# Optimization experiments

Hardware: AMD Instinct MI355X
Metric: run time of the kernel (lower is better)

## Reference

```python
"""Hybrid bidirectional encoder trunk: DEPTH layers, each laid out as
  macaron half-step SwiGLU FFN -> parallel-branch token mixing (MLA + bidirectional GLA,
  merged by per-channel sigmoid gates, one output projection) -> macaron half-step SwiGLU FFN.
Every sub-layer uses sandwich RMSNorm: pre-norm on its input and post-norm on its output,
and the post-norm output is what gets added to the residual.
The same parameter arrays process two request groups:
  x_prompt (BATCH, SEQ, D_MODEL)          -> y_prompt (BATCH, SEQ, D_MODEL)
  x_sample (DEC_BATCH, DEC_SEQ, D_MODEL)  -> y_sample (DEC_BATCH, DEC_SEQ, D_MODEL)
"""
import jax, jax.numpy as jnp
from jax import lax
import numpy as np

D_MODEL = 1024
BATCH = 1
SEQ = 16384
DEPTH = 4
DEC_BATCH = 2
DEC_SEQ = 16384

MLA_HEADS = 8
NOPE_DIM = 64
ROPE_DIM = 32
QK_DIM = NOPE_DIM + ROPE_DIM
MLA_V_DIM = 64
Q_LORA = 256
KV_LORA = 128
MLA_WIDTH = MLA_HEADS * MLA_V_DIM
ROPE_THETA = 10000.0
Q_BLOCK = 128
GLA_HEADS = 4
GLA_KEY = D_MODEL // 2
GLA_VAL = D_MODEL
GLA_DK = GLA_KEY // GLA_HEADS
GLA_DV = GLA_VAL // GLA_HEADS
GATE_RANK = 16
GATE_NORM = 16.0
CHUNK = 64
D_FF = 2816
EPS = 1e-6
P_IN = Q_LORA + KV_LORA + ROPE_DIM + 2 * GLA_KEY + GLA_VAL + 2 * GATE_RANK + GLA_VAL + 2 * D_MODEL


def _rmsnorm(x, g):
    xf = x.astype(jnp.float32)
    y = xf * lax.rsqrt(jnp.mean(xf * xf, axis=-1, keepdims=True) + EPS)
    return (y * g.astype(jnp.float32)).astype(x.dtype)


def _swiglu(u, w_in, w_out):
    a, b = jnp.split(u @ w_in, 2, axis=-1)
    return (jax.nn.silu(a) * b) @ w_out


def _rope_tables(s):
    inv_freq = 1.0 / (ROPE_THETA ** (jnp.arange(0, ROPE_DIM, 2, dtype=jnp.float32) / ROPE_DIM))
    ang = jnp.arange(s, dtype=jnp.float32)[:, None] * inv_freq[None, :]
    return jnp.cos(ang)[:, None, :], jnp.sin(ang)[:, None, :]


def _rope(x, cos, sin):
    half = ROPE_DIM // 2
    c, s = cos.astype(x.dtype), sin.astype(x.dtype)
    x1, x2 = x[..., :half], x[..., half:]
    return jnp.concatenate([x1 * c - x2 * s, x2 * c + x1 * s], axis=-1)


def _mla(cq, ckv, kpe, q_norm_g, w_uq, kv_norm_g, w_ukv):
    b, s, _ = cq.shape
    cos, sin = _rope_tables(s)
    q = (_rmsnorm(cq, q_norm_g) @ w_uq).reshape(b, s, MLA_HEADS, QK_DIM)
    q = jnp.concatenate([q[..., :NOPE_DIM], _rope(q[..., NOPE_DIM:], cos, sin)], axis=-1)
    kv = (_rmsnorm(ckv, kv_norm_g) @ w_ukv).reshape(b, s, MLA_HEADS, NOPE_DIM + MLA_V_DIM)
    k_nope, v = kv[..., :NOPE_DIM], kv[..., NOPE_DIM:]
    k_pe = _rope(kpe[:, :, None, :], cos, sin)
    k = jnp.concatenate([k_nope, jnp.broadcast_to(k_pe, (b, s, MLA_HEADS, ROPE_DIM))], axis=-1)
    scale = QK_DIM ** -0.5
    nq = s // Q_BLOCK
    qb = q.reshape(b, nq, Q_BLOCK, MLA_HEADS, QK_DIM).transpose(1, 0, 2, 3, 4)

    def attend(q_blk):
        sc = jnp.einsum('bqhd,bkhd->bhqk', q_blk, k).astype(jnp.float32) * scale
        p = jax.nn.softmax(sc, axis=-1).astype(v.dtype)
        return jnp.einsum('bhqk,bkhd->bqhd', p, v)

    o = lax.map(attend, qb)
    return o.transpose(1, 0, 2, 3, 4).reshape(b, s, MLA_WIDTH)


def _gla_chunked(q, k, v, g):
    b, s, h, dk = q.shape
    dv = v.shape[-1]
    n = s // CHUNK
    to_c = lambda t: t.reshape(b, n, CHUNK, h, t.shape[-1]).transpose(0, 3, 1, 2, 4)
    q, k, v, g = to_c(q), to_c(k), to_c(v), to_c(g)
    cb = jnp.cumsum(g, axis=3)
    cb_last = cb[:, :, :, -1:, :]
    q_t = q * jnp.exp(cb)
    k_t = k * jnp.exp(-cb)
    k_s = k * jnp.exp(cb_last - cb)
    mask = jnp.tril(jnp.ones((CHUNK, CHUNK), dtype=bool))
    att = jnp.where(mask, jnp.einsum('bhncd,bhned->bhnce', q_t, k_t), 0.0)
    o_intra = jnp.einsum('bhnce,bhnev->bhncv', att, v)
    u = jnp.einsum('bhncd,bhncv->bhndv', k_s, v)
    decay = jnp.exp(cb_last[:, :, :, 0, :])

    def step(state, inp):
        d, uc = inp
        return d[..., None] * state + uc, state

    init = jnp.zeros((b, h, dk, dv), jnp.float32)
    _, s_prev = lax.scan(step, init, (jnp.moveaxis(decay, 2, 0), jnp.moveaxis(u, 2, 0)))
    s_prev = jnp.moveaxis(s_prev, 0, 2)
    o = o_intra + jnp.einsum('bhncd,bhndv->bhncv', q_t, s_prev)
    return o.transpose(0, 2, 3, 1, 4).reshape(b, s, h, dv)


def _gla(gq, gk, gv, ga, gog, wa2_f, ba_f, wa2_b, ba_b, norm_g):
    b, s, _ = gq.shape
    f32 = jnp.float32
    q = gq.reshape(b, s, GLA_HEADS, GLA_DK).astype(f32) * (GLA_DK ** -0.5)
    k = gk.reshape(b, s, GLA_HEADS, GLA_DK).astype(f32)
    v = gv.reshape(b, s, GLA_HEADS, GLA_DV).astype(f32)
    ga_f, ga_b = ga[..., :GATE_RANK], ga[..., GATE_RANK:]
    g_f = (jax.nn.log_sigmoid((ga_f @ wa2_f + ba_f).astype(f32)) / GATE_NORM).reshape(b, s, GLA_HEADS, GLA_DK)
    g_b = (jax.nn.log_sigmoid((ga_b @ wa2_b + ba_b).astype(f32)) / GATE_NORM).reshape(b, s, GLA_HEADS, GLA_DK)
    fl = lambda t: jnp.flip(t, axis=1)
    o = _gla_chunked(q, k, v, g_f) + fl(_gla_chunked(fl(q), fl(k), fl(v), fl(g_b)))
    o = _rmsnorm(o, norm_g)
    o = o * jax.nn.silu(gog.reshape(b, s, GLA_HEADS, GLA_DV).astype(f32))
    return o.reshape(b, s, GLA_VAL).astype(gq.dtype)


def _split_in(z):
    sizes = (Q_LORA, KV_LORA, ROPE_DIM, GLA_KEY, GLA_KEY, GLA_VAL, 2 * GATE_RANK, GLA_VAL, 2 * D_MODEL)
    idx = np.cumsum(sizes)[:-1].tolist()
    return jnp.split(z, idx, axis=-1)


def _trunk(x, ffn1_pre_g, ffn1_w_in, ffn1_w_out, ffn1_post_g, mix_pre_g, w_in,
           q_norm_g, w_uq, kv_norm_g, w_ukv, w_oa, gla_wa2_f, gla_ba_f, gla_wa2_b, gla_ba_b,
           gla_norm_g, w_ob, w_out, mix_post_g, ffn2_pre_g, ffn2_w_in, ffn2_w_out, ffn2_post_g):
    for l in range(DEPTH):
        x = x + 0.5 * _rmsnorm(_swiglu(_rmsnorm(x, ffn1_pre_g[l]), ffn1_w_in[l], ffn1_w_out[l]), ffn1_post_g[l])
        u = _rmsnorm(x, mix_pre_g[l])
        cq, ckv, kpe, gq, gk, gv, ga, gog, bg = _split_in(u @ w_in[l])
        o_a = _mla(cq, ckv, kpe, q_norm_g[l], w_uq[l], kv_norm_g[l], w_ukv[l]) @ w_oa[l]
        o_b = _gla(gq, gk, gv, ga, gog, gla_wa2_f[l], gla_ba_f[l], gla_wa2_b[l], gla_ba_b[l], gla_norm_g[l]) @ w_ob[l]
        gate = jax.nn.sigmoid(bg)
        merged = gate[..., :D_MODEL] * o_a + gate[..., D_MODEL:] * o_b
        x = x + _rmsnorm(merged @ w_out[l], mix_post_g[l])
        x = x + 0.5 * _rmsnorm(_swiglu(_rmsnorm(x, ffn2_pre_g[l]), ffn2_w_in[l], ffn2_w_out[l]), ffn2_post_g[l])
    return x


def setup_inputs(seed: int = 0) -> dict:
    key = jax.random.key(seed)
    ks = iter(jax.random.split(key, 32))
    nrm = lambda shape, fan_in: jax.random.normal(next(ks), shape, jnp.float32) * (fan_in ** -0.5)
    gain = lambda n: 1.0 + 0.05 * jax.random.normal(next(ks), (DEPTH, n), jnp.float32)
    bias = lambda n: 0.01 * jax.random.normal(next(ks), (DEPTH, n), jnp.float32)
    return {
        "x_prompt": jax.random.normal(next(ks), (BATCH, SEQ, D_MODEL), jnp.float32),
        "x_sample": jax.random.normal(next(ks), (DEC_BATCH, DEC_SEQ, D_MODEL), jnp.float32),
        "ffn1_pre_g": gain(D_MODEL),
        "ffn1_w_in": nrm((DEPTH, D_MODEL, 2 * D_FF), D_MODEL),
        "ffn1_w_out": nrm((DEPTH, D_FF, D_MODEL), D_FF),
        "ffn1_post_g": gain(D_MODEL),
        "mix_pre_g": gain(D_MODEL),
        "w_in": nrm((DEPTH, D_MODEL, P_IN), D_MODEL),
        "q_norm_g": gain(Q_LORA),
        "w_uq": nrm((DEPTH, Q_LORA, MLA_HEADS * QK_DIM), Q_LORA),
        "kv_norm_g": gain(KV_LORA),
        "w_ukv": nrm((DEPTH, KV_LORA, MLA_HEADS * (NOPE_DIM + MLA_V_DIM)), KV_LORA),
        "w_oa": nrm((DEPTH, MLA_WIDTH, D_MODEL), MLA_WIDTH),
        "gla_wa2_f": nrm((DEPTH, GATE_RANK, GLA_KEY), GATE_RANK),
        "gla_ba_f": bias(GLA_KEY),
        "gla_wa2_b": nrm((DEPTH, GATE_RANK, GLA_KEY), GATE_RANK),
        "gla_ba_b": bias(GLA_KEY),
        "gla_norm_g": gain(GLA_DV),
        "w_ob": nrm((DEPTH, GLA_VAL, D_MODEL), GLA_VAL),
        "w_out": nrm((DEPTH, D_MODEL, D_MODEL), D_MODEL),
        "mix_post_g": gain(D_MODEL),
        "ffn2_pre_g": gain(D_MODEL),
        "ffn2_w_in": nrm((DEPTH, D_MODEL, 2 * D_FF), D_MODEL),
        "ffn2_w_out": nrm((DEPTH, D_FF, D_MODEL), D_FF),
        "ffn2_post_g": gain(D_MODEL),
    }


def reference(x_prompt, x_sample, ffn1_pre_g, ffn1_w_in, ffn1_w_out, ffn1_post_g, mix_pre_g, w_in,
              q_norm_g, w_uq, kv_norm_g, w_ukv, w_oa, gla_wa2_f, gla_ba_f, gla_wa2_b, gla_ba_b,
              gla_norm_g, w_ob, w_out, mix_post_g, ffn2_pre_g, ffn2_w_in, ffn2_w_out, ffn2_post_g):
    y_prompt = _trunk(x_prompt, ffn1_pre_g, ffn1_w_in, ffn1_w_out, ffn1_post_g, mix_pre_g, w_in,
                      q_norm_g, w_uq, kv_norm_g, w_ukv, w_oa, gla_wa2_f, gla_ba_f, gla_wa2_b, gla_ba_b,
                      gla_norm_g, w_ob, w_out, mix_post_g, ffn2_pre_g, ffn2_w_in, ffn2_w_out, ffn2_post_g)
    y_sample = _trunk(x_sample, ffn1_pre_g, ffn1_w_in, ffn1_w_out, ffn1_post_g, mix_pre_g, w_in,
                      q_norm_g, w_uq, kv_norm_g, w_ukv, w_oa, gla_wa2_f, gla_ba_f, gla_wa2_b, gla_ba_b,
                      gla_norm_g, w_ob, w_out, mix_post_g, ffn2_pre_g, ffn2_w_in, ffn2_w_out, ffn2_post_g)
    return (y_prompt, y_sample)
```

## Files before the change

### kernel.hip

```cpp
#include <hip/hip_runtime.h>
#include <hip/hip_cooperative_groups.h>
#include <cstdio>
namespace cg = cooperative_groups;

typedef unsigned short u16;
typedef short bf16x8 __attribute__((ext_vector_type(8)));
typedef short s16x4 __attribute__((ext_vector_type(4)));
typedef float f32x16 __attribute__((ext_vector_type(16)));
typedef __bf16 bf2_t __attribute__((ext_vector_type(2)));
typedef float f2_t __attribute__((ext_vector_type(2)));
typedef unsigned u32x4 __attribute__((ext_vector_type(4)));
#define DI __device__ __forceinline__
#define MFMA(a, b, c) __builtin_amdgcn_mfma_f32_32x32x16_bf16((a), (b), (c), 0, 0, 0)

constexpr int SEQ = 16384;
constexpr int NSEQ = 3;
constexpr int MALL = SEQ * NSEQ;
constexpr int DM = 1024;
constexpr int DFF = 2816;
constexpr int NFF2 = 5632;
constexpr int PIN = 5568;
constexpr int ZLD = 5632;
constexpr int Z_CQ = 0, Z_CKV = 256, Z_KPE = 384, Z_GQ = 416, Z_GK = 928, Z_GV = 1440, Z_GA = 2464, Z_GOG = 2496, Z_BG = 3520;
constexpr float EPS = 1e-6f;
// ... 134 lines not shown
constexpr int GEMM_LDS = 2 * 128 * LROW * 2;

struct Acc { f32x16 a[4][2]; };

DI void acc_zero(Acc& c) {
#pragma unroll
  for (int i = 0; i < 4; ++i)
#pragma unroll
    for (int j = 0; j < 2; ++j)
#pragma unroll
      for (int k = 0; k < 16; ++k) c.a[i][j][k] = 0.f;
}

DI void gll16(const u16* g, char* l) {
  __builtin_amdgcn_global_load_lds((const __attribute__((address_space(1))) unsigned*)g,
                                   (__attribute__((address_space(3))) unsigned*)l, 16, 0, 0);
}
DI void gemm_kloop(const u16* __restrict__ A, int lda, const u16* __restrict__ B, int ldb, int K, u16* smem, Acc& c) {
  const int t = opaque_tid();
  const int lane = t & 63, w = t >> 6, r = lane & 31, h = lane >> 5;
  const int wm = w >> 1, wn = w & 1;
  char* lds = (char*)smem;
  const int nk = K >> 5;
  const int row0 = t >> 2, c0 = t & 3;
  const int sw0 = (c0 ^ ((row0 >> 2) & 3)) * 8;
  const u16* ga0 = A + (size_t)row0 * lda + sw0;
  const u16* gb0 = B + (size_t)row0 * ldb + sw0;
  const size_t a64 = (size_t)64 * lda, b64 = (size_t)64 * ldb;
  const int loff = t * 16;
#define GEMM_ISSUE(kt_, st_)                                         \
  do {                                                               \
    const int kk_ = ((kt_) < nk ? (kt_) : (nk - 1)) * 32;            \
    char* sp_ = lds + (st_) * 24576 + loff;                          \
    gll16(ga0 + kk_, sp_);                                           \
    gll16(ga0 + a64 + kk_, sp_ + 4096);                              \
    gll16(ga0 + 2 * a64 + kk_, sp_ + 8192);                          \
    gll16(ga0 + 3 * a64 + kk_, sp_ + 12288);                         \
    gll16(gb0 + kk_, sp_ + 16384);                                   \
    gll16(gb0 + b64 + kk_, sp_ + 20480);                             \
  } while (0)
  __syncthreads();
  GEMM_ISSUE(0, 0);
  GEMM_ISSUE(1, 1);
  const int fsw = (r >> 2) & 3;
  const int aoff = (wm * 128 + r) * 64, boff = 16384 + (wn * 64 + r) * 64;
  int scur = 0, snext = 2;
  for (int kt = 0; kt < nk; ++kt) {
    asm volatile("s_waitcnt vmcnt(6)" ::: "memory");
    __builtin_amdgcn_s_barrier();
    asm volatile("" ::: "memory");
    GEMM_ISSUE(kt + 2, snext);
    __builtin_amdgcn_sched_barrier(0);
    const char* st = lds + scur * 24576;
#pragma unroll
    for (int ks = 0; ks < 2; ++ks) {
      const int q = ((ks * 2 + h) ^ fsw) * 16;
      bf16x8 fa[4], fb[2];
#pragma unroll
      for (int i = 0; i < 4; ++i) fa[i] = *(const bf16x8*)(st + aoff + i * 2048 + q);
#pragma unroll
      for (int i = 0; i < 2; ++i) fb[i] = *(const bf16x8*)(st + boff + i * 2048 + q);
#pragma unroll
      for (int i = 0; i < 4; ++i)
#pragma unroll
        for (int j = 0; j < 2; ++j) c.a[i][j] = MFMA(fa[i], fb[j], c.a[i][j]);
    }
    __builtin_amdgcn_sched_barrier(0);
    snext = scur;
    scur = (scur == 2) ? 0 : scur + 1;
  }
  asm volatile("s_waitcnt vmcnt(0)" ::: "memory");
  __builtin_amdgcn_s_barrier();
  asm volatile("" ::: "memory");
#undef GEMM_ISSUE
}

DI void row_scales(const u16* __restrict__ base, int ld, int K, float* sc, int NR) {
  const int t = opaque_tid();
  const int row = (NR == 256) ? t : (t >> 1);
  const int part = (NR == 256) ? 0 : (t & 1);
  const int len = (NR == 256) ? K : (K / 2);
  const u16* p = base + (size_t)row * ld + part * len;
  float ss = 0.f;
  for (int i0 = 0; i0 < len / 8; i0 += 8) {
    u32x4 v[8];
#pragma unroll
    for (int i = 0; i < 8; ++i) v[i] = *(const u32x4*)(p + (i0 + i) * 8);
#pragma unroll
    for (int i = 0; i < 8; ++i)
#pragma unroll
      for (int j = 0; j < 4; ++j) { float a = bflo(v[i][j]), b = bfhi(v[i][j]); ss += a * a + b * b; }
  }
  if (NR != 256) ss += __shfl_xor(ss, 1);
  if (part == 0) sc[row] = rsqrtf(ss / (float)K + EPS);
}


template <int NI, class V, class R>
DI void epi_store(u16* smem, V val, R rowfn) {
  const int t = opaque_tid();
  const int lane = t & 63, w = t >> 6, r = lane & 31, h = lane >> 5;
  char* reg = (char*)smem + w * 18432;
#pragma unroll
  for (int mi = 0; mi < 4; ++mi)
#pragma unroll
    for (int ni = 0; ni < NI; ++ni)
#pragma unroll
      for (int i = 0; i < 16; ++i)
        *(u16*)(reg + (mi * 32 + crow(i, h)) * 144 + (ni * 32 + r) * 2) = f2bf(val(mi, ni, i));
  __builtin_amdgcn_sched_barrier(0);
  constexpr int CPR = NI * 4;
  constexpr int RPI = 64 / CPR;
  const int rr = lane / CPR, ch = lane % CPR;
#pragma unroll
  for (int k = 0; k < 128 / RPI; ++k) {
    const int row = k * RPI + rr;
    u32x4 v = *(const u32x4*)(reg + row * 144 + ch * 16);
    rowfn(row, ch * 8, v);
  }
}

DI void tile_coords(int id, int MT, int NT, int& tm, int& tn) {
  const int per = 32 * NT;
  const int sr = id / per, rem = id - sr * per;
  tn = rem >> 5;
  tm = sr * 32 + (rem & 31);
}

#define EPI_LOOP                                   \
  _Pragma("unroll") for (int mi = 0; mi < 4; ++mi) \
  _Pragma("unroll") for (int ni = 0; ni < 2; ++ni) \
  _Pragma("unroll") for (int i = (__builtin_amdgcn_sched_barrier(0), 0); i < 16; ++i)

constexpr int SMEM_BYTES = 74752;

__global__ void __launch_bounds__(256, 2) fwd_megakernel(Params p) {
  cg::grid_group grid = cg::this_grid();
  __shared__ __attribute__((aligned(16))) char smem_raw[SMEM_BYTES];
  u16* smem = (u16*)smem_raw;
  const int G = gridDim.x, bid = blockIdx.x;
  __shared__ uint4 xb_words;
  if (threadIdx.x == 0) xb_words = make_uint4(0u, 0u, 0u, 0u);
  __syncthreads();
  XcdBarrier xb = xcd_barrier_post((unsigned*)(p.ws + OFF_BAR), (volatile LAS unsigned*)&xb_words);

  char* ws = p.ws;
#define Wb ((u16*)(ws + OFF_WB))
#define ropec ((float*)(ws + OFF_ROPE))
#define ropes (((float*)(ws + OFF_ROPE)) + SEQ * 16)
#define Hb ((u16*)(ws + OFF_H))
#define Yb ((u16*)(ws + OFF_Y))
#define ACT ((u16*)(ws + OFF_ACT))
#define Z ((u16*)(ws + OFF_Z))
#define Qb ((u16*)(ws + OFF_Q))
#define KN ((u16*)(ws + OFF_KN))
#define VT ((u16*)(ws + OFF_VT))
#define KPE ((u16*)(ws + OFF_KPE))
#define OA ((u16*)(ws + OFF_OA))
#define ST ((u16*)(ws + OFF_ST))
#define DEC ((float*)(ws + OFF_DEC))
#define GC ((float*)(ws + OFF_GC))
#define OG ((u16*)(ws + OFF_OG))
#define MG ((u16*)(ws + OFF_MG))
  float* X = p.out;

  auto convert_weights = [&](int l) __attribute__((always_inline)) {
    const int t = opaque_tid();
    const int lane = t & 63, w = t >> 6, r = lane & 31, h = lane >> 5;
    const int wm = w >> 1, wn = w & 1;
    (void)lane; (void)r; (void)h; (void)wm; (void)wn;
    float* tile = (float*)smem_raw;
    for (int mat = 0; mat < 11; ++mat) {
      const float* src; int K, N; size_t dst; int map; const float* ksc = nullptr;
      switch (mat) {
// ... 194 lines not shown
#pragma unroll
            for (int rr = 0; rr < 16; ++rr) pre += gar[cc * 32 + rr] * wcol[rr];
            cb += (fminf(pre, 0.f) - __logf(1.f + __expf(-fabsf(pre)))) * (1.f / 16.f);
            gc[cc * 512] = cb;
            krow_out[cc] = f2bf(bf2f(sk[cc * 128 + d]) * __expf(tot - cb));
          }
        }
        for (int half = 0; half < 2; ++half) {
          __syncthreads();
          {
            const int cc = t & 63, part = t >> 6;
#pragma unroll
            for (int q = 0; q < 4; ++q) {
              const int cg8 = (part * 4 + q) * 8;
              uint4 v = *(const uint4*)(Z + (size_t)(t0 + cc) * ZLD + Z_GV + hd * 256 + half * 128 + cg8);
              unsigned u[4] = {v.x, v.y, v.z, v.w};
#pragma unroll
              for (int j = 0; j < 4; ++j) {
                vT[(cg8 + 2 * j) * LROW + cc] = (u16)(u[j] & 0xffffu);
                vT[(cg8 + 2 * j + 1) * LROW + cc] = (u16)(u[j] >> 16);
              }
            }
          }
          __syncthreads();
#pragma unroll
          for (int dir = 0; dir < 2; ++dir) {
            f32x16 acc[4];
#pragma unroll
            for (int j = 0; j < 4; ++j)
#pragma unroll
              for (int k = 0; k < 16; ++k) acc[j][k] = 0.f;
#pragma unroll
            for (int ks = 0; ks < 4; ++ks) {
              bf16x8 fa = *(const bf16x8*)(vT + (w * 32 + r) * LROW + ks * 16 + h * 8);
#pragma unroll
              for (int nt = 0; nt < 4; ++nt) {
                bf16x8 fb = *(const bf16x8*)(ksT + (dir * 128 + nt * 32 + r) * LROW + ks * 16 + h * 8);
                acc[nt] = MFMA(fb, fa, acc[nt]);
              }
            }
            u16* stp = ST + ((size_t)(n * 4 + hd) * 2 + dir) * 32768;
#pragma unroll
            for (int nt = 0; nt < 4; ++nt)
#pragma unroll
              for (int g4 = 0; g4 < 4; ++g4) {
                uint2 o;
                o.x = pk2(acc[nt][4 * g4 + 0], acc[nt][4 * g4 + 1]);
                o.y = pk2(acc[nt][4 * g4 + 2], acc[nt][4 * g4 + 3]);
                *(uint2*)(stp + (unsigned)((half * 128 + w * 32 + r) * 128 + nt * 32 + 8 * g4 + 4 * h)) = o;
              }
          }
        }
      }
      for (int q = bid; q < NQ; q += G) {
        const int t = opaque_tid();
        const int lane = t & 63, w = t >> 6, r = lane & 31, h = lane >> 5;
        const int wm = w >> 1, wn = w & 1;
        (void)lane; (void)r; (void)h; (void)wm; (void)wn;
        const int tm = q / 6, tn = q % 6;
        const int m0 = tm * 256, n0 = tn * 128;
        __syncthreads();
        row_scales(Z + (size_t)m0 * ZLD + Z_CQ, ZLD, 256, sc, 256);
        Acc c; acc_zero(c);
        gemm_kloop(Z + (size_t)m0 * ZLD + Z_CQ, ZLD, Wb + W_UQ + (size_t)n0 * 256, 256, 256, smem, c);
        {
          const unsigned obase = (unsigned)((m0 + wm * 128) * 768 + n0 + wn * 64);
          epi_store<2>(smem,
            [&](int mi, int ni, int i) {
              const int cb0 = n0 + wn * 64 + ni * 32;
              const bool rope = ((cb0 >> 5) % 3) == 2;
              const int rl = wm * 128 + mi * 32 + crow(i, h);
              float v = c.a[mi][ni][i] * sc[rl];
              const float pv = __shfl_xor(v, 16);
              if (rope) {
                const int row = m0 + rl;
                const float cs = ropec[row * 16 + (r & 15)], sn = ropes[row * 16 + (r & 15)];
                v = (r < 16) ? (v * cs - pv * sn) : (v * cs + pv * sn);
              }
              return v * qscale;
            },
            [&](int row, int col, u32x4 v) { *(u32x4*)(Qb + obase + (unsigned)(row * 768 + col)) = v; });
        }
      }
      for (int q = G - 1 - bid; q < NK; q += G) {
        const int t = opaque_tid();
        const int lane = t & 63, w = t >> 6, r = lane & 31, h = lane >> 5;
        const int wm = w >> 1, wn = w & 1;
        (void)lane; (void)r; (void)h; (void)wm; (void)wn;
        const int tm = q >> 2, tn = q & 3;
        const int m0 = tm * 256, n0 = tn * 128;
        __syncthreads();
        row_scales(Z + (size_t)m0 * ZLD + Z_CKV, ZLD, 128, sc, 256);
        Acc c; acc_zero(c);
        gemm_kloop(Z + (size_t)m0 * ZLD + Z_CKV, ZLD, Wb + W_KN + (size_t)n0 * 128, 128, 128, smem, c);
        {
          const unsigned obase = (unsigned)((m0 + wm * 128) * 512 + n0 + wn * 64);
          epi_store<2>(smem,
            [&](int mi, int ni, int i) { return c.a[mi][ni][i] * sc[wm * 128 + mi * 32 + crow(i, h)]; },
            [&](int row, int col, u32x4 v) { *(u32x4*)(KN + obase + (unsigned)(row * 512 + col)) = v; });
        }
      }
      for (int q = G - 1 - bid; q < NV; q += G) {
        const int t = opaque_tid();
        const int lane = t & 63, w = t >> 6, r = lane & 31, h = lane >> 5;
        const int wm = w >> 1, wn = w & 1;
        (void)lane; (void)r; (void)h; (void)wm; (void)wn;
        const int tm = q & 1, tn = q >> 1;
        const int m0 = tm * 256, n0 = tn * 128;
        __syncthreads();
        row_scales(Z + (size_t)n0 * ZLD + Z_CKV, ZLD, 128, sc, 128);
        Acc c; acc_zero(c);
        gemm_kloop(Wb + W_V + (size_t)m0 * 128, 128, Z + (size_t)n0 * ZLD + Z_CKV, ZLD, 128, smem, c);
        {
          const unsigned obase = (unsigned)((m0 + wm * 128) * SEQ + n0 + wn * 64);
          epi_store<2>(smem,
            [&](int mi, int ni, int i) { return c.a[mi][ni][i] * sc[wn * 64 + ni * 32 + r]; },
            [&](int row, int col, u32x4 v) { *(u32x4*)(VT + obase + (unsigned)(row * SEQ + col)) = v; });
        }
      }
      for (int q = G - 1 - bid; q < NPE; q += G) {
        const int t = opaque_tid();
        const int lane = t & 63, w = t >> 6, r = lane & 31, h = lane >> 5;
        const int wm = w >> 1, wn = w & 1;
        (void)lane; (void)r; (void)h; (void)wm; (void)wn;
        const int tok = q * 256 + t;
        const u16* src = Z + (size_t)tok * ZLD + Z_KPE;
        float v[32];
#pragma unroll
        for (int j = 0; j < 4; ++j) {
          uint4 u = *(const uint4*)(src + j * 8);
          unsigned uu[4] = {u.x, u.y, u.z, u.w};
#pragma unroll
          for (int k = 0; k < 4; ++k) { v[j * 8 + 2 * k] = bflo(uu[k]); v[j * 8 + 2 * k + 1] = bfhi(uu[k]); }
        }
        float o[32];
#pragma unroll
        for (int i = 0; i < 16; ++i) {
          const float cs = ropec[tok * 16 + i], sn = ropes[tok * 16 + i];
          o[i] = v[i] * cs - v[i + 16] * sn;
          o[i + 16] = v[i + 16] * cs + v[i] * sn;
        }
#pragma unroll
        for (int j = 0; j < 4; ++j) {
          uint4 u;
          u.x = pk2(o[j * 8 + 0], o[j * 8 + 1]); u.y = pk2(o[j * 8 + 2], o[j * 8 + 3]);
          u.z = pk2(o[j * 8 + 4], o[j * 8 + 5]); u.w = pk2(o[j * 8 + 6], o[j * 8 + 7]);
          *(uint4*)(KPE + (size_t)tok * 32 + j * 8) = u;
        }
      }
    }
  };

  auto attn_phase = [&](bool do_scan) __attribute__((always_inline)) {
    const int t = opaque_tid();
    const int lane = t & 63, w = t >> 6, r = lane & 31, h = lane >> 5;
    const int wm = w >> 1, wn = w & 1;
    (void)lane; (void)r; (void)h; (void)wm; (void)wn;
    if (do_scan) for (int id = bid; id < 512; id += G) {
      const int e = id * 256 + t;
      const int d2 = e & 63, v = (e >> 6) & 255, dir = (e >> 14) & 1, hd = e >> 15;
      float s0 = 0.f, s1 = 0.f;
      for (int i = 0; i < NCHUNK; ++i) {
        const int n = dir ? (NCHUNK - 1 - i) : i;
        const size_t base = ((size_t)(n * 4 + hd) * 2 + dir);
        unsigned* sp = (unsigned*)(ST + base * 32768 + (size_t)v * 128 + 2 * d2);
        const unsigned u = *sp;
        const float2 dc = *(const float2*)(DEC + base * 128 + 2 * d2);
        *sp = pk2(s0, s1);
        s0 = dc.x * s0 + bflo(u);
        s1 = dc.y * s1 + bfhi(u);
      }
    }
    constexpr int KROW = 104;
    constexpr int ABUF = 64 * KROW + 64 * LROW;
    u16* sK = smem;
    u16* sV = smem + 64 * KROW;
    for (int id = bid; id < 8 * 64; id += G) {
      const int hd = id & 7, qb = id >> 3;
      const int q0 = qb * 256 + w * 64;
      bf16x8 bq[2][6];
#pragma unroll
      for (int qt = 0; qt < 2; ++qt)
#pragma unroll
        for (int ks = 0; ks < 6; ++ks) bq[qt][ks] = *(const bf16x8*)(Qb + (size_t)(q0 + qt * 32 + r) * 768 + hd * 96 + ks * 16 + h * 8);
      f32x16 O[2][2];
#pragma unroll
      for (int j = 0; j < 2; ++j)
#pragma unroll
        for (int qt = 0; qt < 2; ++qt)
#pragma unroll
          for (int k = 0; k < 16; ++k) O[j][qt][k] = 0.f;
      float m[2] = {0.f, 0.f}, lsum[2] = {0.f, 0.f};
      const int kr = t >> 2, kc = t & 3;
      const u16* knp = KN + (size_t)kr * 512 + hd * 64 + kc * 16;
      const u16* kpp = KPE + (size_t)kr * 32 + kc * 8;
      const u16* vpp = VT + (size_t)(hd * 64 + kr) * SEQ + kc * 16;
      u32x4 rk[3], rv[2];
      rk[0] = *(const u32x4*)(knp);
      rk[1] = *(const u32x4*)(knp + 8);
      rk[2] = *(const u32x4*)(kpp);
      rv[0] = *(const u32x4*)(vpp);
      rv[1] = *(const u32x4*)(vpp + 8);
      __syncthreads();
      *(u32x4*)(sK + kr * KROW + kc * 16) = rk[0];
      *(u32x4*)(sK + kr * KROW + kc * 16 + 8) = rk[1];
      *(u32x4*)(sK + kr * KROW + 64 + kc * 8) = rk[2];
      *(u32x4*)(sV + kr * LROW + kc * 16) = rv[0];
      *(u32x4*)(sV + kr * LROW + kc * 16 + 8) = rv[1];
      rk[0] = *(const u32x4*)(knp + (size_t)64 * 512);
      rk[1] = *(const u32x4*)(knp + (size_t)64 * 512 + 8);
      rk[2] = *(const u32x4*)(kpp + (size_t)64 * 32);
      rv[0] = *(const u32x4*)(vpp + 64);
      rv[1] = *(const u32x4*)(vpp + 64 + 8);
      __syncthreads();
      int cur = 0;
      for (int key0 = 0; key0 < SEQ; key0 += 64) {
        const u16* cK = sK + cur * ABUF;
        const u16* cV = sV + cur * ABUF;
        {
          u16* nK = sK + (cur ^ 1) * ABUF;
          u16* nV = sV + (cur ^ 1) * ABUF;
          *(u32x4*)(nK + kr * KROW + kc * 16) = rk[0];
          *(u32x4*)(nK + kr * KROW + kc * 16 + 8) = rk[1];
          *(u32x4*)(nK + kr * KROW + 64 + kc * 8) = rk[2];
          *(u32x4*)(nV + kr * LROW + kc * 16) = rv[0];
          *(u32x4*)(nV + kr * LROW + kc * 16 + 8) = rv[1];
          const int kn = (key0 + 128 < SEQ) ? (key0 + 128) : key0;
          rk[0] = *(const u32x4*)(knp + (size_t)kn * 512);
          rk[1] = *(const u32x4*)(knp + (size_t)kn * 512 + 8);
          rk[2] = *(const u32x4*)(kpp + (size_t)kn * 32);
          rv[0] = *(const u32x4*)(vpp + kn);
          rv[1] = *(const u32x4*)(vpp + kn + 8);
        }
        __builtin_amdgcn_sched_barrier(0);
        f32x16 S[2][2];
#pragma unroll
        for (int kt = 0; kt < 2; ++kt)
#pragma unroll
          for (int qt = 0; qt < 2; ++qt)
#pragma unroll
            for (int k = 0; k < 16; ++k) S[kt][qt][k] = -m[qt];
#pragma unroll
        for (int ks = 0; ks < 6; ++ks)
#pragma unroll
          for (int kt = 0; kt < 2; ++kt) {
            bf16x8 fa = *(const bf16x8*)(cK + (kt * 32 + r) * KROW + ks * 16 + h * 8);
            S[kt][0] = MFMA(fa, bq[0][ks], S[kt][0]);
            S[kt][1] = MFMA(fa, bq[1][ks], S[kt][1]);
          }
        bf16x8 pf[2][4];
#pragma unroll
        for (int qt = 0; qt < 2; ++qt) {
          float mloc = S[0][qt][0];
// ... 87 lines not shown
#pragma unroll
        for (int q = 0; q < 8; ++q) {
          const int cg8 = (part * 8 + q) * 8;
          uint4 v = *(const uint4*)(Z + (size_t)(t0 + cc) * ZLD + Z_GV + hd * 256 + cg8);
          unsigned u[4] = {v.x, v.y, v.z, v.w};
#pragma unroll
          for (int j = 0; j < 4; ++j) {
            sVT[(cg8 + 2 * j) * LROW + cc] = (u16)(u[j] & 0xffffu);
            sVT[(cg8 + 2 * j + 1) * LROW + cc] = (u16)(u[j] >> 16);
          }
        }
      }
      f32x16 acc[4];
#pragma unroll
      for (int j = 0; j < 4; ++j)
#pragma unroll
        for (int k = 0; k < 16; ++k) acc[j][k] = 0.f;
      for (int dir = 0; dir < 2; ++dir) {
        __syncthreads();
        {
          const int cc = t >> 2, dp = (t & 3) * 32;
          const u16* qp = Z + (size_t)(t0 + cc) * ZLD + Z_GQ + hd * 128 + dp;
          const u16* kp = Z + (size_t)(t0 + cc) * ZLD + Z_GK + hd * 128 + dp;
          const float* gp = GC + (size_t)dir * SEQ * 512 + (size_t)(t0 + cc) * 512 + hd * 128 + dp;
#pragma unroll
          for (int j = 0; j < 4; ++j) {
            uint4 qv = *(const uint4*)(qp + j * 8);
            uint4 kv = *(const uint4*)(kp + j * 8);
            float4 g0 = *(const float4*)(gp + j * 8);
            float4 g1 = *(const float4*)(gp + j * 8 + 4);
            const float gg[8] = {g0.x, g0.y, g0.z, g0.w, g1.x, g1.y, g1.z, g1.w};
            const unsigned qu[4] = {qv.x, qv.y, qv.z, qv.w};
            const unsigned ku[4] = {kv.x, kv.y, kv.z, kv.w};
            unsigned qo[4], ko[4];
#pragma unroll
            for (int k = 0; k < 4; ++k) {
              const float e0 = __expf(gg[2 * k]), e1 = __expf(gg[2 * k + 1]);
              qo[k] = pk2(bflo(qu[k]) * qs * e0, bfhi(qu[k]) * qs * e1);
              ko[k] = pk2(bflo(ku[k]) / e0, bfhi(ku[k]) / e1);
            }
            *(uint4*)(sQ + cc * QROW + dp + j * 8) = make_uint4(qo[0], qo[1], qo[2], qo[3]);
            *(uint4*)(sKt + cc * QROW + dp + j * 8) = make_uint4(ko[0], ko[1], ko[2], ko[3]);
            __builtin_amdgcn_sched_barrier(0);
          }
        }
        __syncthreads();
        const u16* bqp = sQ + (cs * 32 + r) * QROW + h * 8;
        f32x16 at[2];
#pragma unroll
        for (int et = 0; et < 2; ++et) {
#pragma unroll
          for (int k = 0; k < 16; ++k) at[et][k] = 0.f;
#pragma unroll
          for (int ks = 0; ks < 8; ++ks) {
            bf16x8 fa = *(const bf16x8*)(sKt + (et * 32 + r) * QROW + ks * 16 + h * 8);
            bf16x8 fbq = *(const bf16x8*)(bqp + ks * 16);
            at[et] = MFMA(fa, fbq, at[et]);
          }
          const int cidx = cs * 32 + r;
#pragma unroll
          for (int k = 0; k < 16; ++k) {
            const int e = et * 32 + crow(k, h);
            const bool keep = dir ? (e >= cidx) : (e <= cidx);
            at[et][k] = keep ? at[et][k] : 0.f;
          }
        }
#pragma unroll
        for (int s2 = 0; s2 < 4; ++s2) {
          const int et = s2 >> 1, s = s2 & 1;
          unsigned pw[4];
#pragma unroll
          for (int j = 0; j < 4; ++j) pw[j] = pk2(at[et][8 * s + 2 * j], at[et][8 * s + 2 * j + 1]);
          bf16x8 pf = __builtin_bit_cast(bf16x8, make_uint4(pw[0], pw[1], pw[2], pw[3]));
#pragma unroll
          for (int mt = 0; mt < 4; ++mt) {
            const u16* vp = sVT + (vh * 128 + mt * 32 + r) * LROW + et * 32 + 16 * s + 4 * h;
            uint2 lo = *(const uint2*)(vp);
            uint2 hi = *(const uint2*)(vp + 8);
            bf16x8 fv = __builtin_bit_cast(bf16x8, make_uint4(lo.x, lo.y, hi.x, hi.y));
            acc[mt] = MFMA(fv, pf, acc[mt]);
          }
        }
        const u16* stp = ST + ((size_t)(n * 4 + hd) * 2 + dir) * 32768;
        {
          bf16x8 fs[2][4];
#pragma unroll
          for (int ks = 0; ks < 4; ++ks) fs[0][ks] = *(const bf16x8*)(stp + (size_t)(vh * 128 + r) * 128 + ks * 16 + h * 8);
#pragma unroll
          for (int bb = 0; bb < 8; ++bb) {
            const int mt = bb >> 1, kb = bb & 1;
            if (bb + 1 < 8) {
              const int mt1 = (bb + 1) >> 1, kb1 = (bb + 1) & 1;
#pragma unroll
              for (int ks = 0; ks < 4; ++ks) fs[(bb + 1) & 1][ks] = *(const bf16x8*)(stp + (size_t)(vh * 128 + mt1 * 32 + r) * 128 + (kb1 * 4 + ks) * 16 + h * 8);
            }
            __builtin_amdgcn_sched_barrier(0);
#pragma unroll
            for (int ks = 0; ks < 4; ++ks) { bf16x8 fbq = *(const bf16x8*)(bqp + (kb * 4 + ks) * 16); acc[mt] = MFMA(fs[bb & 1][ks], fbq, acc[mt]); }
            __builtin_amdgcn_sched_barrier(0);
          }
        }
      }
      float ss = 0.f;
#pragma unroll
      for (int mt = 0; mt < 4; ++mt)
#pragma unroll
        for (int k = 0; k < 16; ++k) ss += acc[mt][k] * acc[mt][k];
      ss += __shfl_xor(ss, 32);
      if (h == 0) sred[vh * 64 + cs * 32 + r] = ss;
      __syncthreads();
      const float rs = rsqrtf((sred[cs * 32 + r] + sred[64 + cs * 32 + r]) * (1.f / 256.f) + EPS);
#pragma unroll
      for (int mt = 0; mt < 4; ++mt)
#pragma unroll
        for (int g4 = 0; g4 < 4; ++g4) {
          uint2 o;
          o.x = pk2(acc[mt][4 * g4 + 0] * rs, acc[mt][4 * g4 + 1] * rs);
          o.y = pk2(acc[mt][4 * g4 + 2] * rs, acc[mt][4 * g4 + 3] * rs);
          *(uint2*)(sO + (cs * 32 + r) * OROW + vh * 128 + mt * 32 + 8 * g4 + 4 * h) = o;
        }
      __syncthreads();
      {
        const int t3 = opaque_tid();
        const int cc = t3 >> 2, vp0 = (t3 & 3) * 64;
        const float* ng = in_ptr(p, 17) + (size_t)l * 256;
#pragma unroll
        for (int j = 0; j < 8; ++j) {
          const int v0 = vp0 + j * 8;
          uint4 ov = *(const uint4*)(sO + cc * OROW + v0);
          uint4 gv = *(const uint4*)(Z + (size_t)(t0 + cc) * ZLD + Z_GOG + hd * 256 + v0);
          float4 n0 = *(const float4*)(ng + v0), n1 = *(const float4*)(ng + v0 + 4);
          const float nn[8] = {n0.x, n0.y, n0.z, n0.w, n1.x, n1.y, n1.z, n1.w};
          const unsigned ou[4] = {ov.x, ov.y, ov.z, ov.w};
          const unsigned gu[4] = {gv.x, gv.y, gv.z, gv.w};
          unsigned res[4];
#pragma unroll
          for (int k = 0; k < 4; ++k)
            res[k] = pk2(bflo(ou[k]) * nn[2 * k] * siluf_(bflo(gu[k])), bfhi(ou[k]) * nn[2 * k + 1] * siluf_(bfhi(gu[k])));
          *(uint4*)(OG + (size_t)(t0 + cc) * DM + hd * 256 + v0) = make_uint4(res[0], res[1], res[2], res[3]);
        }
      }
    }
  };

  auto merge_phase = [&]() __attribute__((always_inline)) {
    const int t = opaque_tid();
    const int lane = t & 63, w = t >> 6, r = lane & 31, h = lane >> 5;
    const int wm = w >> 1, wn = w & 1;
    (void)lane; (void)r; (void)h; (void)wm; (void)wn;
    const int MT = SEQ / 256, NT = DM / 128;
    for (int id = bid; id < MT * NT; id += G) {
      int tm, tn; tile_coords(id, MT, NT, tm, tn);
      const int m0 = tm * 256, n0 = tn * 128;
      Acc c; acc_zero(c);
      gemm_kloop(OA + (size_t)m0 * 512, 512, Wb + W_OA + (size_t)n0 * 512, 512, 512, smem, c);
      {
        const unsigned zbase = (unsigned)((m0 + wm * 128) * ZLD + Z_BG + n0 + wn * 64);
        const unsigned obase = (unsigned)((m0 + wm * 128) * DM + n0 + wn * 64);
        epi_store<2>(smem,
          [&](int mi, int ni, int i) { return c.a[mi][ni][i]; },
          [&](int row, int col, u32x4 v) {
            const u32x4 g = *(const u32x4*)(Z + zbase + (unsigned)(row * ZLD + col));
            u32x4 o;
#pragma unroll
            for (int k = 0; k < 4; ++k) o[k] = pk2(bflo(v[k]) * sigmoidf_(bflo(g[k])), bfhi(v[k]) * sigmoidf_(bfhi(g[k])));
            *(u32x4*)(MG + obase + (unsigned)(row * DM + col)) = o;
          });
      }
      acc_zero(c);
      gemm_kloop(OG + (size_t)m0 * DM, DM, Wb + W_OB + (size_t)n0 * DM, DM, DM, smem, c);
      {
        const int t2 = opaque_tid();
        const int wm2 = t2 >> 7, wn2 = (t2 >> 6) & 1;
        const unsigned zbase = (unsigned)((m0 + wm2 * 128) * ZLD + Z_BG + DM + n0 + wn2 * 64);
        const unsigned obase = (unsigned)((m0 + wm2 * 128) * DM + n0 + wn2 * 64);
        epi_store<2>(smem,
          [&](int mi, int ni, int i) { return c.a[mi][ni][i]; },
          [&](int row, int col, u32x4 v) {
            const u32x4 g = *(const u32x4*)(Z + zbase + (unsigned)(row * ZLD + col));
            const u32x4 pm = *(const u32x4*)(MG + obase + (unsigned)(row * DM + col));
            u32x4 o;
// ... 95 lines not shown
```

Baseline: 30.26 ms.

## Batch scan loads, rebalance MLA tile start offsets, simplify row-scale and state loops

The chunk-state scan now issues 16 state and decay loads before doing the dependent recurrence and stores, so memory latency overlaps instead of serialising per chunk. The K, V and PE tile loops now start at an offset that continues round-robin from where the previous loop ended, rather than all starting from the last block, to spread work across blocks. The row-scale reduction loop is reduced to one 16-byte load per iteration, and the state-times-query MFMA loop drops its double-buffered prefetch. These two simplifications lower register pressure but give up some load/compute overlap.

```diff
diff --git a/kernel.hip b/kernel.hip
--- a/kernel.hip
+++ b/kernel.hip
@@ -240,14 +240,10 @@
   const int len = (NR == 256) ? K : (K / 2);
   const u16* p = base + (size_t)row * ld + part * len;
   float ss = 0.f;
-  for (int i0 = 0; i0 < len / 8; i0 += 8) {
-    u32x4 v[8];
-#pragma unroll
-    for (int i = 0; i < 8; ++i) v[i] = *(const u32x4*)(p + (i0 + i) * 8);
-#pragma unroll
-    for (int i = 0; i < 8; ++i)
-#pragma unroll
-      for (int j = 0; j < 4; ++j) { float a = bflo(v[i][j]), b = bfhi(v[i][j]); ss += a * a + b * b; }
+  for (int i = 0; i < len / 8; ++i) {
+    u32x4 v = *(const u32x4*)(p + i * 8);
+#pragma unroll
+    for (int j = 0; j < 4; ++j) { float a = bflo(v[j]), b = bfhi(v[j]); ss += a * a + b * b; }
   }
   if (NR != 256) ss += __shfl_xor(ss, 1);
   if (part == 0) sc[row] = rsqrtf(ss / (float)K + EPS);
@@ -608,7 +604,7 @@
             [&](int row, int col, u32x4 v) { *(u32x4*)(Qb + obase + (unsigned)(row * 768 + col)) = v; });
         }
       }
-      for (int q = G - 1 - bid; q < NK; q += G) {
+      for (int q = (bid + G - (NQ % G)) % G; q < NK; q += G) {
         const int t = opaque_tid();
         const int lane = t & 63, w = t >> 6, r = lane & 31, h = lane >> 5;
         const int wm = w >> 1, wn = w & 1;
@@ -626,7 +622,7 @@
             [&](int row, int col, u32x4 v) { *(u32x4*)(KN + obase + (unsigned)(row * 512 + col)) = v; });
         }
       }
-      for (int q = G - 1 - bid; q < NV; q += G) {
+      for (int q = (bid + G - ((NQ + NK) % G)) % G; q < NV; q += G) {
         const int t = opaque_tid();
         const int lane = t & 63, w = t >> 6, r = lane & 31, h = lane >> 5;
         const int wm = w >> 1, wn = w & 1;
@@ -644,7 +640,7 @@
             [&](int row, int col, u32x4 v) { *(u32x4*)(VT + obase + (unsigned)(row * SEQ + col)) = v; });
         }
       }
-      for (int q = G - 1 - bid; q < NPE; q += G) {
+      for (int q = (bid + G - ((NQ + NK + NV) % G)) % G; q < NPE; q += G) {
         const int t = opaque_tid();
         const int lane = t & 63, w = t >> 6, r = lane & 31, h = lane >> 5;
         const int wm = w >> 1, wn = w & 1;
@@ -686,15 +682,25 @@
       const int e = id * 256 + t;
       const int d2 = e & 63, v = (e >> 6) & 255, dir = (e >> 14) & 1, hd = e >> 15;
       float s0 = 0.f, s1 = 0.f;
-      for (int i = 0; i < NCHUNK; ++i) {
-        const int n = dir ? (NCHUNK - 1 - i) : i;
-        const size_t base = ((size_t)(n * 4 + hd) * 2 + dir);
-        unsigned* sp = (unsigned*)(ST + base * 32768 + (size_t)v * 128 + 2 * d2);
-        const unsigned u = *sp;
-        const float2 dc = *(const float2*)(DEC + base * 128 + 2 * d2);
-        *sp = pk2(s0, s1);
-        s0 = dc.x * s0 + bflo(u);
-        s1 = dc.y * s1 + bfhi(u);
+      const size_t eoff = (size_t)v * 128 + 2 * d2;
+      for (int i0 = 0; i0 < NCHUNK; i0 += 16) {
+        unsigned uu[16];
+        float2 dd[16];
+#pragma unroll
+        for (int j = 0; j < 16; ++j) {
+          const int n = dir ? (NCHUNK - 1 - (i0 + j)) : (i0 + j);
+          const size_t base = ((size_t)(n * 4 + hd) * 2 + dir);
+          uu[j] = *(const unsigned*)(ST + base * 32768 + eoff);
+          dd[j] = *(const float2*)(DEC + base * 128 + 2 * d2);
+        }
+#pragma unroll
+        for (int j = 0; j < 16; ++j) {
+          const int n = dir ? (NCHUNK - 1 - (i0 + j)) : (i0 + j);
+          const size_t base = ((size_t)(n * 4 + hd) * 2 + dir);
+          *(unsigned*)(ST + base * 32768 + eoff) = pk2(s0, s1);
+          s0 = dd[j].x * s0 + bflo(uu[j]);
+          s1 = dd[j].y * s1 + bfhi(uu[j]);
+        }
       }
     }
     constexpr int KROW = 104;
@@ -948,21 +954,15 @@
           }
         }
         const u16* stp = ST + ((size_t)(n * 4 + hd) * 2 + dir) * 32768;
-        {
-          bf16x8 fs[2][4];
-#pragma unroll
-          for (int ks = 0; ks < 4; ++ks) fs[0][ks] = *(const bf16x8*)(stp + (size_t)(vh * 128 + r) * 128 + ks * 16 + h * 8);
-#pragma unroll
-          for (int bb = 0; bb < 8; ++bb) {
-            const int mt = bb >> 1, kb = bb & 1;
-            if (bb + 1 < 8) {
-              const int mt1 = (bb + 1) >> 1, kb1 = (bb + 1) & 1;
-#pragma unroll
-              for (int ks = 0; ks < 4; ++ks) fs[(bb + 1) & 1][ks] = *(const bf16x8*)(stp + (size_t)(vh * 128 + mt1 * 32 + r) * 128 + (kb1 * 4 + ks) * 16 + h * 8);
-            }
-            __builtin_amdgcn_sched_barrier(0);
-#pragma unroll
-            for (int ks = 0; ks < 4; ++ks) { bf16x8 fbq = *(const bf16x8*)(bqp + (kb * 4 + ks) * 16); acc[mt] = MFMA(fs[bb & 1][ks], fbq, acc[mt]); }
+#pragma unroll
+        for (int mt = 0; mt < 4; ++mt) {
+#pragma unroll
+          for (int kb = 0; kb < 2; ++kb) {
+            bf16x8 fs[4];
+#pragma unroll
+            for (int ks = 0; ks < 4; ++ks) fs[ks] = *(const bf16x8*)(stp + (size_t)(vh * 128 + mt * 32 + r) * 128 + (kb * 4 + ks) * 16 + h * 8);
+#pragma unroll
+            for (int ks = 0; ks < 4; ++ks) { bf16x8 fbq = *(const bf16x8*)(bqp + (kb * 4 + ks) * 16); acc[mt] = MFMA(fs[ks], fbq, acc[mt]); }
             __builtin_amdgcn_sched_barrier(0);
           }
         }
```

After: 29.58 ms. 2.3% less time.
